# Performance work log

Measured on AMD Instinct MI355X. Metric: run time of the kernel, lower is better.

The kernel has to match this reference:

```python
import math
import jax
import jax.numpy as jnp
from jax import lax
import numpy as np

D_MODEL = 2048
BATCH = 4
SEQ = 2048
DEPTH = 1
DEC_BATCH = 128
DEC_SEQ = 8
PAST_LEN = 2048
PAGE_SIZE = 128

A_HEADS = 8
A_KV_GROUPS = 2
A_HPG = A_HEADS // A_KV_GROUPS
A_HEAD_DIM = D_MODEL // 16
A_WIDTH = A_HEADS * A_HEAD_DIM
A_KV_WIDTH = A_KV_GROUPS * A_HEAD_DIM
CMP_BLOCK = 32
CMP_STRIDE = 16
SLC_BLOCK = 64
N_SELECT = 16
WINDOW = 512
QUERY_BLOCK = 128
B_HEADS = 8
B_KEY_DIM = D_MODEL // 16
B_VAL_DIM = D_MODEL // 16
B_WIDTH = B_HEADS * B_VAL_DIM
HGRN_CHUNK = 64
MIX_WIDTH = A_WIDTH + B_WIDTH
REL_BUCKETS = 32
REL_MAX_DIST = 128
EPS = 1e-6
IN_SPLITS = (A_WIDTH, 6 * A_KV_WIDTH, 3 * A_HEADS, A_WIDTH, B_HEADS * B_KEY_DIM, B_HEADS * B_KEY_DIM, B_WIDTH, B_WIDTH)


def _rms_norm(x, g):
    xf = x.astype(jnp.float32)
    y = xf * lax.rsqrt(jnp.mean(xf * xf, axis=-1, keepdims=True) + EPS)
    return (y * g.astype(jnp.float32)).astype(x.dtype)


def _masked_softmax(logits, mask):
    z = jnp.where(mask, logits.astype(jnp.float32), -jnp.inf)
    m = jnp.max(z, axis=-1, keepdims=True)
    m = jnp.where(jnp.isfinite(m), m, 0.0)
    e = jnp.where(mask, jnp.exp(z - m), 0.0)
    s = jnp.sum(e, axis=-1, keepdims=True)
    return e / jnp.where(s > 0, s, 1.0)


def _rel_bucket(dist):
    n = jnp.maximum(dist, 0)
    exact = REL_BUCKETS // 2
    scale = (REL_BUCKETS - exact) / math.log(REL_MAX_DIST / exact)
    large = exact + (jnp.log(jnp.maximum(n, exact).astype(jnp.float32) / exact) * scale).astype(jnp.int32)
    return jnp.where(n < exact, n, jnp.minimum(large, REL_BUCKETS - 1))


def _cmp_to_slc(n_cmp, n_slc):
    c0 = jnp.arange(n_cmp)[:, None] * CMP_STRIDE
    s0 = jnp.arange(n_slc)[None, :] * SLC_BLOCK
    ov = jnp.minimum(c0 + CMP_BLOCK, s0 + SLC_BLOCK) - jnp.maximum(c0, s0)
    return jnp.maximum(ov, 0).astype(jnp.float32) / CMP_STRIDE


def _nsa_sparse_seq(q, kv_cmp, kv_slc, qpos, w_cmp_k, w_cmp_v, pe_k, pe_v, g_k_cmp, rel_bias):
    t, g, hpg, dh = q.shape
    length = kv_cmp.shape[0]
    bias_g = rel_bias.reshape(REL_BUCKETS, g, hpg)
    n_cmp = (length - CMP_BLOCK) // CMP_STRIDE + 1
    starts = jnp.arange(n_cmp) * CMP_STRIDE
    blk = kv_cmp[starts[:, None] + jnp.arange(CMP_BLOCK)[None, :]]
    k_c = jnp.einsum('clgd,lde->cge', blk[:, :, 0] + pe_k[:, None, :], w_cmp_k.reshape(CMP_BLOCK, dh, dh))
    v_c = jnp.einsum('clgd,lde->cge', blk[:, :, 1] + pe_v[:, None, :], w_cmp_v.reshape(CMP_BLOCK, dh, dh))
    k_c = _rms_norm(k_c, g_k_cmp)
    dist_c = qpos[:, None] - (starts + CMP_BLOCK - 1)[None, :]
    bias_c = jnp.transpose(bias_g[_rel_bucket(dist_c)], (0, 2, 3, 1))
    logit_c = jnp.einsum('tghd,cgd->tghc', q, k_c).astype(jnp.float32) + bias_c
    p_c = _masked_softmax(logit_c, (dist_c >= 0)[:, None, None, :])
    o_c = jnp.einsum('tghc,cgd->tghd', p_c.astype(v_c.dtype), v_c)
    n_slc = -(-length // SLC_BLOCK)
    score = jnp.einsum('tghc,cj->tgj', p_c, _cmp_to_slc(n_cmp, n_slc))
    blk_id = jnp.arange(n_slc)[None, :]
    cur = (qpos // SLC_BLOCK)[:, None]
    valid = (blk_id * SLC_BLOCK <= qpos[:, None])[:, None, :]
    forced = ((blk_id == 0) | (blk_id == cur) | (blk_id == cur - 1))[:, None, :]
    score = jnp.where(valid, jnp.where(forced, jnp.inf, score), -jnp.inf)
    n_sel = min(N_SELECT, n_slc)
    _, sel = lax.top_k(score, n_sel)
    sel_ok = jnp.take_along_axis(jnp.broadcast_to(valid, score.shape), sel, axis=-1)
    pad = n_slc * SLC_BLOCK - length
    kv_b = jnp.pad(kv_slc, ((0, pad), (0, 0), (0, 0), (0, 0))).reshape(n_slc, SLC_BLOCK, 2, g, dh)
    k_blk = jnp.transpose(kv_b[:, :, 0], (2, 0, 1, 3))
    v_blk = jnp.transpose(kv_b[:, :, 1], (2, 0, 1, 3))
    g_idx = jnp.arange(g)[None, :, None]
    offs = jnp.arange(SLC_BLOCK)
    qb = math.gcd(t, QUERY_BLOCK)
    nb = t // qb

    def sel_block(args):
        q_blk, sel_blk, ok_blk, pos_blk = args
        k_g = k_blk[g_idx, sel_blk]
        v_g = v_blk[g_idx, sel_blk]
        dist = pos_blk[:, None, None, None] - (sel_blk[..., None] * SLC_BLOCK + offs)
        mask = ((dist >= 0) & ok_blk[..., None]).reshape(qb, g, 1, n_sel * SLC_BLOCK)
        bias = jnp.moveaxis(bias_g[_rel_bucket(dist), g_idx[..., None]], -1, 2)
        logit = jnp.einsum('qghd,qgnkd->qghnk', q_blk, k_g).astype(jnp.float32) + bias
        p = _masked_softmax(logit.reshape(qb, g, hpg, n_sel * SLC_BLOCK), mask)
        return jnp.einsum('qghm,qgmd->qghd', p.astype(v_g.dtype), v_g.reshape(qb, g, n_sel * SLC_BLOCK, dh))

    o_s = lax.map(sel_block, (q.reshape(nb, qb, g, hpg, dh), sel.reshape(nb, qb, g, n_sel),
                              sel_ok.reshape(nb, qb, g, n_sel), qpos.reshape(nb, qb)))
    return o_c, o_s.reshape(t, g, hpg, dh)


def _window_attn(q, kv, qpos, kpos, rel_bias):
    g, hpg = q.shape[3], q.shape[4]
    dist = qpos[:, :, None] - kpos[:, None, :]
    mask = (dist >= 0) & (dist <= WINDOW) & (kpos[:, None, :] >= 0)
    bias = jnp.transpose(rel_bias.reshape(REL_BUCKETS, g, hpg)[_rel_bucket(dist)], (0, 3, 4, 1, 2))
    logit = jnp.einsum('nbqghd,nbkgd->nbghqk', q, kv[:, :, :, 0]).astype(jnp.float32) + bias[None]
    p = _masked_softmax(logit, mask[None, :, None, None])
    return jnp.einsum('nbghqk,nbkgd->nbqghd', p.astype(kv.dtype), kv[:, :, :, 1])


def _prompt_window(q, kv_win, rel_bias):
    n, t = q.shape[0], q.shape[1]
    qb = math.gcd(t, QUERY_BLOCK)
    nb = t // qb
    kv_pad = jnp.pad(kv_win, ((0, 0), (WINDOW, 0), (0, 0), (0, 0), (0, 0)))
    idx = (jnp.arange(nb) * qb)[:, None] + jnp.arange(WINDOW + qb)[None, :]
    o = _window_attn(q.reshape((n, nb, qb) + q.shape[2:]), kv_pad[:, idx],
                     jnp.arange(t).reshape(nb, qb), idx - WINDOW, rel_bias)
    return o.reshape(q.shape), kv_win[:, -min(WINDOW, t):]


def _sample_window(q, kv_win, buf, past_len, rel_bias):
    kv_all = jnp.concatenate([buf, kv_win], axis=1)
    wb, t = buf.shape[1], q.shape[1]
    qpos = (past_len + jnp.arange(t))[None]
    kpos = (past_len - wb + jnp.arange(wb + t))[None]
    o = _window_attn(q[:, None], kv_all[:, None], qpos, kpos, rel_bias)[:, 0]
    return o, kv_all[:, -min(WINDOW, wb + t):]


def _hgrn2(q, k, v, log_f, s0):
    n, t, h, dk = q.shape
    dv = v.shape[-1]
    c = math.gcd(t, HGRN_CHUNK)
    nc = t // c

    def chunks(a):
        return jnp.moveaxis(a.astype(jnp.float32).reshape((n, nc, c) + a.shape[2:]), 1, 0)

    tri = jnp.tril(jnp.ones((c, c), bool))[None, :, :, None, None]

    def step(s, xs):
        qc, kc, vc, lf = xs
        b = jnp.cumsum(lf, axis=1)
        decay = jnp.exp(jnp.where(tri, b[:, :, None] - b[:, None, :], -jnp.inf))
        att = jnp.einsum('nthk,ntshk,nshk->nths', qc, decay, kc)
        o = jnp.einsum('nths,nshv->nthv', att, vc) + jnp.einsum('nthk,nhkv->nthv', qc * jnp.exp(b), s)
        b_last = b[:, -1]
        s = jnp.exp(b_last)[..., None] * s + jnp.einsum('nshk,nshv->nhkv', kc * jnp.exp(b_last[:, None] - b), vc)
        return s, o

    s, o = lax.scan(step, s0.astype(jnp.float32), (chunks(q), chunks(k), chunks(v), chunks(log_f)))
    return jnp.moveaxis(o, 0, 1).reshape(n, t, h, dv), s


def _project(x, g_norm, w_in, g_q, g_k_slc, g_k_win, lb):
    n, t, _ = x.shape
    g, hpg, dh = A_KV_GROUPS, A_HPG, A_HEAD_DIM
    h = _rms_norm(x, g_norm)
    cuts = np.cumsum(IN_SPLITS)[:-1].tolist()
    q_a, kv_raw, gate, z_a, q_b, f_b, i_b, z_b = jnp.split(h @ w_in, cuts, axis=-1)
    q_a = _rms_norm(q_a.reshape(n, t, g, hpg, dh), g_q) * (dh ** -0.5)
    kv_raw = kv_raw.reshape(n, t, 3, 2, g, dh)
    kv_cmp = kv_raw[:, :, 0]
    kv_slc = jnp.stack([_rms_norm(kv_raw[:, :, 1, 0], g_k_slc), kv_raw[:, :, 1, 1]], axis=2)
    kv_win = jnp.stack([_rms_norm(kv_raw[:, :, 2, 0], g_k_win), kv_raw[:, :, 2, 1]], axis=2)
    gate = jax.nn.sigmoid(gate.astype(jnp.float32)).reshape(n, t, 3, g, hpg)
    f = lb + (1.0 - lb) * jax.nn.sigmoid(f_b.astype(jnp.float32))
    shp = (n, t, B_HEADS, B_KEY_DIM)
    return (q_a, kv_cmp, kv_slc, kv_win, gate, z_a, q_b.reshape(shp), (1.0 - f).reshape(shp),
            i_b.reshape(n, t, B_HEADS, B_VAL_DIM), jnp.log(f).reshape(shp), z_b)


def _combine(x, gate, o_c, o_s, o_w, z_a, o_h, z_b, g_o, w_out):
    n, t, _ = x.shape
    gt = gate[..., None]
    o_a = (gt[:, :, 0] * o_c + gt[:, :, 1] * o_s + gt[:, :, 2] * o_w).reshape(n, t, A_WIDTH).astype(x.dtype) * jax.nn.silu(z_a)
    o_b = _rms_norm(o_h, g_o).reshape(n, t, B_WIDTH).astype(x.dtype) * jax.nn.silu(z_b)
    return x + jnp.concatenate([o_a, o_b], axis=-1) @ w_out


def setup_inputs(seed: int = 0) -> dict:
    key = jax.random.key(seed)
    k = jax.random.split(key, 22)
    n_pages = PAST_LEN // PAGE_SIZE
    n_used = DEC_BATCH * n_pages
    n_pool = n_used + (n_used + 3) // 4
    wb = min(WINDOW, PAST_LEN)
    g, dh = A_KV_GROUPS, A_HEAD_DIM
    n_in = sum(IN_SPLITS)

    def nrm(kk, shape, s=1.0):
        return s * jax.random.normal(kk, shape, jnp.float32)

    page_table = jax.random.permutation(k[6], n_pool)[:n_used].reshape(DEC_BATCH, n_pages).astype(jnp.int32)
    return {
        'x_prompt': nrm(k[0], (BATCH, SEQ, D_MODEL)),
        'x_sample': nrm(k[1], (DEC_BATCH, DEC_SEQ, D_MODEL)),
        'cache_kv_cmp': nrm(k[2], (DEPTH, n_pool, PAGE_SIZE, 2, g, dh)),
        'cache_kv_slc': nrm(k[3], (DEPTH, n_pool, PAGE_SIZE, 2, g, dh)),
        'cache_kv_win': nrm(k[4], (DEPTH, DEC_BATCH, wb, 2, g, dh)),
        'state_hgrn': nrm(k[5], (DEPTH, DEC_BATCH, B_HEADS, B_KEY_DIM, B_VAL_DIM), 0.5),
        'page_table': page_table,
        'g_norm': 1.0 + nrm(k[7], (DEPTH, D_MODEL), 0.02),
        'w_in': nrm(k[8], (DEPTH, D_MODEL, n_in), D_MODEL ** -0.5),
        'w_out': nrm(k[9], (DEPTH, MIX_WIDTH, D_MODEL), MIX_WIDTH ** -0.5),
        'g_q': 1.0 + nrm(k[10], (DEPTH, dh), 0.02),
        'g_k_slc': 1.0 + nrm(k[11], (DEPTH, dh), 0.02),
# ... rest of the reference not shown
```

## Files before the change

### kernel.hip

```cpp
#include <hip/hip_runtime.h>
#include <stdint.h>
#include <stdio.h>

#define XB_TMO      128
#define XB_XCNT(j)  (256  + 64 * (j))
#define XB_XSUB(j)  (1280 + 64 * (j))
#define XB_XGEN(j)  (2304 + 64 * (j))
#define XB_TOP      3328
#define XB_TOPGEN   3392
#define XCD_BAR_WORDS 3456
#define XB_SPIN_CAP (1u << 18)
#define LAS __attribute__((address_space(3)))

__device__ __forceinline__ unsigned xb_ld(unsigned* p)              { return __hip_atomic_load(p, __ATOMIC_RELAXED, __HIP_MEMORY_SCOPE_AGENT); }
__device__ __forceinline__ unsigned xb_add(unsigned* p, unsigned v) { return __hip_atomic_fetch_add(p, v, __ATOMIC_RELAXED, __HIP_MEMORY_SCOPE_AGENT); }
__device__ __forceinline__ unsigned xb_xcc_id() { return (unsigned)__builtin_amdgcn_s_getreg((3 << 11) | 20) & 0xFu; }
#define XB_SPIN(cond, bar) do { unsigned _sp = 0; while (cond) { __builtin_amdgcn_s_sleep(1); \
    if ((++_sp & 255u) == 0u) { if (xb_ld(&(bar)[XB_TMO])) break; if (_sp > XB_SPIN_CAP) { atomicAdd(&(bar)[XB_TMO], 1u); break; } } } } while (0)

struct XcdBarrier {
    unsigned* bar; unsigned x;
    volatile LAS unsigned* st;
};

__device__ __forceinline__ XcdBarrier xcd_barrier_post(unsigned* bar, volatile LAS unsigned* st) {
    XcdBarrier b; b.bar = bar; b.x = xb_xcc_id(); b.st = st;
    if (threadIdx.x == 0) (void)xb_add(&bar[XB_XCNT(b.x)], 1u);
    return b;
}
__device__ __forceinline__ void xcd_barrier_complete(unsigned* bar, unsigned x, unsigned& nloc, unsigned& nx) {
    const unsigned G = gridDim.x * gridDim.y * gridDim.z;
    unsigned sum, cnt, mine, sp = 0u;
    for (;;) {
        sum = 0u; cnt = 0u; mine = 0u;
#pragma unroll
        for (unsigned j = 0; j < 16; ++j) { const unsigned c = xb_ld(&bar[XB_XCNT(j)]); sum += c; cnt += (c > 0u) ? 1u : 0u; mine = (j == x) ? c : mine; }
        if (sum == G) break;
        __builtin_amdgcn_s_sleep(1);
        if ((++sp & 255u) == 0u) { if (xb_ld(&bar[XB_TMO])) break; if (sp > XB_SPIN_CAP) { atomicAdd(&bar[XB_TMO], 1u); break; } }
    }
    nloc = mine > 0u ? mine : 1u; nx = cnt > 0u ? cnt : 1u;
}
__device__ __forceinline__ void xcd_barrier(const XcdBarrier& b) {
    asm volatile("s_waitcnt vmcnt(0)" ::: "memory");
    __syncthreads();
    if (threadIdx.x == 0) {
        unsigned* bar = b.bar;
        __builtin_amdgcn_s_waitcnt(0);
        unsigned nloc = b.st[0], nx = b.st[1];
        if (nloc == 0u) { xcd_barrier_complete(bar, b.x, nloc, nx); b.st[0] = nloc; b.st[1] = nx; }
        const unsigned old = xb_add(&bar[XB_XSUB(b.x)], 1u);
        const unsigned gen = old / nloc;
        if (old + 1u == (gen + 1u) * nloc) {
            __builtin_amdgcn_fence(__ATOMIC_RELEASE, "agent");
            asm volatile("s_waitcnt vmcnt(0)" ::: "memory");
            const unsigned og = xb_add(&bar[XB_TOP], 1u);
            const unsigned tg = og / nx;
            if (og + 1u == (tg + 1u) * nx) xb_add(&bar[XB_TOPGEN], 1u);
            else XB_SPIN(xb_ld(&bar[XB_TOPGEN]) == tg, bar);
            __builtin_amdgcn_fence(__ATOMIC_ACQUIRE, "agent");
            xb_add(&bar[XB_XGEN(b.x)], 1u);
            asm volatile("s_waitcnt vmcnt(0)" ::: "memory");
        } else {
            XB_SPIN(xb_ld(&bar[XB_XGEN(b.x)]) == gen, bar);
            __builtin_amdgcn_fence(__ATOMIC_ACQUIRE, "agent");
            asm volatile("s_waitcnt vmcnt(0)" ::: "memory");
        }
    }
    __syncthreads();
}


namespace pg8 {
#define PG8_LAS __attribute__((address_space(3)))
typedef unsigned short bf16_t;
typedef short bf16x8 __attribute__((ext_vector_type(8)));
typedef float f32x4 __attribute__((ext_vector_type(4)));
typedef unsigned u32x4 __attribute__((ext_vector_type(4)));
constexpr int BM = 256, BK = 64, HALF = 128, HTB = HALF * BK * 2, STAGE_BYTES = 8 * HTB, NXCD = 8, WGM = 8;

__host__ __device__ __forceinline__ int lds_byte(int r, int c) { const int st = (r >> 4) * 2 + (c >> 5), rr = r & 15, cc = c & 31, ob = rr * 64 + cc * 2; return st * 1024 + (ob ^ (((ob >> 9) & 1) << 5)); }
__host__ __device__ __forceinline__ void stage_rc(int b, int& R, int& C) { const int st = b / 1024, sb = b % 1024, swz = sb ^ (((sb >> 9) & 1) << 5); R = (st >> 1) * 16 + swz / 64; C = (st & 1) * 32 + (swz % 64) / 2; }
__host__ __device__ __forceinline__ int perm32(int rho) { const int n = rho >> 4, i = rho & 15; return 8 * (i >> 2) + 4 * n + (i & 3); }

struct Unit { int pm, pn; };
struct Gemm { const bf16_t* A; const bf16_t* Bt; int M, N, K; };

struct StaticOrder {
    int nM, nN, nwg, G, c;
    __host__ __device__ void init(int M, int N, int G_, int c_) { nM = M / BM; nN = N / BM; nwg = nM * nN; G = G_; c = c_; }
    __host__ __device__ bool next(int i, Unit& u) const {
        const long L = (long)i * G + c; if (L >= nwg) return false;
        int wgid = (int)L; { const int q = nwg / NXCD, r = nwg % NXCD, xcd = wgid % NXCD, off = wgid / NXCD; wgid = (xcd < r ? xcd * (q + 1) : r * (q + 1) + (xcd - r) * q) + off; }
        const int nig = WGM * nN, gid = wgid / nig, fm = gid * WGM, gsz = (nM - fm) < WGM ? (nM - fm) : WGM;
        u.pm = fm + ((wgid % nig) % gsz); u.pn = (wgid % nig) / gsz; return true;
    }
    __device__ __forceinline__ void a_ready(const Unit&) const {}
    __device__ __forceinline__ void done(const Unit&) const {}
};

__device__ __forceinline__ unsigned cvt_pk_bf16(float lo, float hi) { unsigned r; asm volatile("v_cvt_pk_bf16_f32 %0, %1, %2" : "=v"(r) : "v"(lo), "v"(hi)); return r; }

struct EpiF32 {
    static constexpr bool PERM = false, AFTER_DRAIN = false;
    float* C; int ldc;
    __device__ __forceinline__ void operator()(const f32x4 (&acc)[2][2][4][2], const Unit& u, int wr, int wc, int fr, int fq) const {
        const int row0 = u.pm * BM + wr * 64 + fr, col0 = u.pn * BM + wc * 32 + 4 * fq;
#pragma unroll
        for (int ai = 0; ai < 2; ++ai)
#pragma unroll
            for (int m = 0; m < 4; ++m) { float* rowp = C + (size_t)(row0 + ai * HALF + m * 16) * ldc + col0;
#pragma unroll
                for (int bj = 0; bj < 2; ++bj)
#pragma unroll
                    for (int n = 0; n < 2; ++n) *(f32x4*)(rowp + bj * HALF + n * 16) = acc[ai][bj][m][n]; }
    }
};
struct EpiMix {
    static constexpr bool PERM = true, AFTER_DRAIN = false;
    float* F; bf16_t* H; int ldh;
    __device__ __forceinline__ void operator()(const f32x4 (&acc)[2][2][4][2], const Unit& u, int wr, int wc, int fr, int fq) const {
        const int row0 = u.pm * BM + wr * 64 + fr;
        if (u.pn < 12) {
            const int col0 = u.pn * BM + wc * 32 + 8 * fq;
#pragma unroll
            for (int ai = 0; ai < 2; ++ai)
#pragma unroll
                for (int m = 0; m < 4; ++m) { float* rowp = F + (size_t)(row0 + ai * HALF + m * 16) * 3072 + col0;
#pragma unroll
                    for (int bj = 0; bj < 2; ++bj) { *(f32x4*)(rowp + bj * HALF) = acc[ai][bj][m][0]; *(f32x4*)(rowp + bj * HALF + 4) = acc[ai][bj][m][1]; } }
        } else {
            const int col0 = (u.pn - 12) * BM + wc * 32 + 8 * fq;
#pragma unroll
            for (int ai = 0; ai < 2; ++ai)
#pragma unroll
                for (int m = 0; m < 4; ++m) { bf16_t* rowp = H + (size_t)(row0 + ai * HALF + m * 16) * ldh + col0;
#pragma unroll
                    for (int bj = 0; bj < 2; ++bj) { const f32x4 v0 = acc[ai][bj][m][0], v1 = acc[ai][bj][m][1];
                        u32x4 w; w.x = cvt_pk_bf16(v0[0], v0[1]); w.y = cvt_pk_bf16(v0[2], v0[3]); w.z = cvt_pk_bf16(v1[0], v1[1]); w.w = cvt_pk_bf16(v1[2], v1[3]);
                        *(u32x4*)(rowp + bj * HALF) = w; } }
        }
    }
};
#define PG8_RES_LD(q, dst, XROW) { const int ai_ = (q) >> 2, m_ = (q) & 3; const int r_ = row0 + ai_ * HALF + m_ * 16; const float* xr_ = (XROW) + col0; \
        dst[0] = *(const f32x4*)(xr_); dst[1] = *(const f32x4*)(xr_ + 16); dst[2] = *(const f32x4*)(xr_ + HALF); dst[3] = *(const f32x4*)(xr_ + HALF + 16); }
#define PG8_RES_ST(q, src) { const int ai_ = (q) >> 2, m_ = (q) & 3; const int r_ = row0 + ai_ * HALF + m_ * 16; float* rowp_ = C + (size_t)r_ * 2048 + col0; \
        *(f32x4*)(rowp_) = acc[ai_][0][m_][0] + src[0]; *(f32x4*)(rowp_ + 16) = acc[ai_][0][m_][1] + src[1]; \
        *(f32x4*)(rowp_ + HALF) = acc[ai_][1][m_][0] + src[2]; *(f32x4*)(rowp_ + HALF + 16) = acc[ai_][1][m_][1] + src[3]; }
#define PG8_RES_BODY(XROWF) \
        f32x4 xa0[4], xa1[4], xb0[4], xb1[4]; \
        PG8_RES_LD(0, xa0, XROWF(r_)) PG8_RES_LD(1, xa1, XROWF(r_)) PG8_RES_LD(2, xb0, XROWF(r_)) PG8_RES_LD(3, xb1, XROWF(r_)) \
        PG8_RES_ST(0, xa0) PG8_RES_ST(1, xa1) \
        PG8_RES_LD(4, xa0, XROWF(r_)) PG8_RES_LD(5, xa1, XROWF(r_)) \
        PG8_RES_ST(2, xb0) PG8_RES_ST(3, xb1) \
        PG8_RES_LD(6, xb0, XROWF(r_)) PG8_RES_LD(7, xb1, XROWF(r_)) \
        PG8_RES_ST(4, xa0) PG8_RES_ST(5, xa1) PG8_RES_ST(6, xb0) PG8_RES_ST(7, xb1)
struct EpiResF32 {
    static constexpr bool PERM = false, AFTER_DRAIN = false;
    float* C; const float* xp; const float* xs;
    __device__ __forceinline__ void operator()(const f32x4 (&acc)[2][2][4][2], const Unit& u, int wr, int wc, int fr, int fq) const {
        const int row0 = u.pm * BM + wr * 64 + fr, col0 = u.pn * BM + wc * 32 + 4 * fq;
#define PG8_XROW_A(r) ((r) < 8192 ? xp + (size_t)(r) * 2048 : xs + (size_t)((r) - 8192) * 2048)
// ... 329 lines not shown
                     w4 = __builtin_nontemporal_load(sw_ + i4), w5 = __builtin_nontemporal_load(sw_ + i5), w6 = __builtin_nontemporal_load(sw_ + i6), w7 = __builtin_nontemporal_load(sw_ + i7);
            __builtin_nontemporal_store(w0, dw_ + i0); __builtin_nontemporal_store(w1, dw_ + i1); __builtin_nontemporal_store(w2, dw_ + i2); __builtin_nontemporal_store(w3, dw_ + i3);
            __builtin_nontemporal_store(w4, dw_ + i4); __builtin_nontemporal_store(w5, dw_ + i5); __builtin_nontemporal_store(w6, dw_ + i6); __builtin_nontemporal_store(w7, dw_ + i7);
        }
#undef WC_IDX
    }
}

__device__ __forceinline__ void post_token(const Params& p, const int m, const float2 (&v)[20], const float gt, const int lane, const int l2,
                                           const float2 gq, const float2 gs, const float2 gwn) {
        float ss[20];
#pragma unroll
        for (int ch = 0; ch < 20; ++ch) ss[ch] = v[ch].x * v[ch].x + v[ch].y * v[ch].y;
#pragma unroll
        for (int o = 32; o >= 1; o >>= 1) {
#pragma unroll
            for (int ch = 0; ch < 20; ++ch) ss[ch] += __shfl_xor(ss[ch], o, 64);
        }
#pragma unroll
        for (int ch = 0; ch < 8; ++ch) {
            const float r = rsqrtf(ss[ch] * (1.0f / 128) + EPS) * 0.08838834764831845f;
            *(unsigned*)&p.Qb[(size_t)m * 1024 + ch * 128 + l2] = pk2(v[ch].x * r * gq.x, v[ch].y * r * gq.y);
        }
#pragma unroll
        for (int c = 0; c < 12; ++c) {
            const int br = c >> 2, kv = (c >> 1) & 1, gg = c & 1;
            float2 w = v[8 + c];
            if (br >= 1 && kv == 0) {
                const float r = rsqrtf(ss[8 + c] * (1.0f / 128) + EPS);
                const float2 gk = (br == 1) ? gs : gwn;
                w.x *= r * gk.x; w.y *= r * gk.y;
            }
            const int sub = (c & 3) * 128 + l2;
            if (m < MP) {
                const int b = m >> 11, t = m & 2047;
                if (br >= 1)
                    *(unsigned*)&p.KVb[((((size_t)((br - 1) * 2 + kv) * 4 + b) * 2 + gg) * 2048 + t) * 128 + l2] = pk2(w.x, w.y);
                if (br == 0) *(float2*)&p.out[O_CMP_P + (size_t)m * 512 + sub] = w;
                else if (br == 1) *(float2*)&p.out[O_SLC_P + (size_t)m * 512 + sub] = w;
                else if (t >= 1536) *(float2*)&p.out[O_WIN_P + ((size_t)b * 512 + (t - 1536)) * 512 + sub] = w;
            } else {
                const int j = m - MP;
                if (br == 0) *(float2*)&p.out[O_CMP_S + (size_t)j * 512 + sub] = w;
                else if (br == 1) *(float2*)&p.out[O_SLC_S + (size_t)j * 512 + sub] = w;
                else *(float2*)&p.out[O_WIN_S + ((size_t)(j >> 3) * 512 + 504 + (j & 7)) * 512 + sub] = w;
            }
        }
        if (lane < 24) p.GATE[(size_t)m * 24 + lane] = sigmoidf_(gt);
}

__device__ __forceinline__ void ph_post(const Params& p, int bid, int nb) {
    const int lane = threadIdx.x & 63, wave = threadIdx.x >> 6;
    const int gw = bid * 8 + wave, ngw = nb * 8;
    const int l2 = lane * 2;
    const float2 gq = *(const float2*)&p.g_q[l2], gs = *(const float2*)&p.g_k_slc[l2], gwn = *(const float2*)&p.g_k_win[l2];
    for (int m = gw; m < M; m += 2 * ngw) {
        const int m1 = m + ngw;
        const bool has1 = m1 < M;
        const bf16_t* row0 = p.PH + (size_t)m * LDH;
        const bf16_t* row1 = p.PH + (size_t)(has1 ? m1 : m) * LDH;
        float2 v0[20], v1[20];
#pragma unroll
        for (int ch = 0; ch < 20; ++ch) {
            const int col = (ch < 8 ? C_QA + ch * 128 : C_KV + (ch - 8) * 128) + l2;
            const unsigned u0 = *(const unsigned*)&row0[col], u1 = *(const unsigned*)&row1[col];
            v0[ch] = make_float2(bflo(u0), bfhi(u0)); v1[ch] = make_float2(bflo(u1), bfhi(u1));
        }
        const float gt0 = (lane < 24) ? bflo((unsigned)row0[C_GATE + lane]) : 0.f, gt1 = (lane < 24) ? bflo((unsigned)row1[C_GATE + lane]) : 0.f;
        post_token(p, m, v0, gt0, lane, l2, gq, gs, gwn);
        if (has1) post_token(p, m1, v1, gt1, lane, l2, gq, gs, gwn);
    }
}

__device__ __forceinline__ void ph_cmp_mfma(const Params& p, int limit, bool early_stop, unsigned char* smem, int maxu = 1 << 30) {
    typedef pg8::bf16x8 bf16x8;
    typedef pg8::f32x4 f32x4;
    const int tid = threadIdx.x, lane = tid & 63, wid = tid >> 6, wm = wid >> 2, wn = wid & 3, fr = lane & 15, fq = lane >> 4;
    const int arow0 = tid >> 5, apc = tid & 31;
    const int brow0 = tid >> 4, bpc = tid & 15;
    float* Cs = (float*)smem;
    unsigned char* bufA = smem;
    unsigned char* bufB = smem + 32768;
    volatile int* s_u = (volatile int*)(smem + LDS_STAGE + 32);
    for (int nu = 0;; ++nu) {
        __syncthreads();
        if (tid == 0) {
            int uu = limit;
            if (nu < maxu && !(early_stop && __hip_atomic_load(&p.ctr[64], __ATOMIC_RELAXED, __HIP_MEMORY_SCOPE_AGENT) != 0u)) {
                uu = (int)__hip_atomic_fetch_add(&p.ctr[0], 1u, __ATOMIC_RELAXED, __HIP_MEMORY_SCOPE_AGENT);
                if (uu >= limit && limit < NSEQ * 4) {
                    (void)__hip_atomic_fetch_sub(&p.ctr[0], 1u, __ATOMIC_RELAXED, __HIP_MEMORY_SCOPE_AGENT);
                    uu = limit;
                }
            }
            *s_u = uu;
        }
        __syncthreads();
        const int u = *s_u;
        if (u >= limit) break;
        const int n = (u < 512) ? 4 + (u >> 2) : ((u - 512) >> 2);
        const int g = (u >> 1) & 1, kvsel = u & 1;
        const float* abase[8]; size_t lstride;
        if (n >= 4) {
            lstride = 512;
#pragma unroll
            for (int j = 0; j < 8; ++j) {
                const int ar = arow0 + 16 * j;
                const int page = p.page_table[(n - 4) * 16 + (ar >> 3)];
                abase[j] = p.cache_cmp + ((((size_t)page * 128 + 16 * (ar & 7)) * 2 + kvsel) * 2 + g) * 128 + apc * 4;
            }
        } else {
            lstride = LDH / 2;
#pragma unroll
            for (int j = 0; j < 8; ++j)
                abase[j] = (const float*)(p.PH + ((size_t)n * 2048 + 16 * (arow0 + 16 * j)) * LDH + C_KV + kvsel * 256 + g * 128 + (apc & ~1) * 4);
        }
        const bool a16 = (n < 4);
        const bf16_t* bbase = p.Wc_t + ((size_t)kvsel * 256 + brow0) * 2048 + bpc * 8;
        f32x4 acc[4][4];
#pragma unroll
        for (int m = 0; m < 4; ++m)
#pragma unroll
            for (int q = 0; q < 4; ++q) acc[m][q] = (f32x4){0.f, 0.f, 0.f, 0.f};
        f32x4 ra[8]; pg8::u32x4 rb[8];
#pragma unroll
        for (int j = 0; j < 8; ++j) {
            ra[j] = __builtin_nontemporal_load((const f32x4*)abase[j]);
            rb[j] = *(const pg8::u32x4*)(bbase + (size_t)32 * j * 2048);
        }
        for (int ss = 0; ss < 16; ++ss) {
#pragma unroll
            for (int j = 0; j < 8; ++j) {
                const int ar = arow0 + 16 * j, br = brow0 + 32 * j;
                if (a16) { if (!(apc & 1)) *(f32x4*)(bufA + ar * 256 + ((((unsigned)apc >> 1) ^ (unsigned)(ar & 15)) << 4)) = ra[j]; }
                else *(uint2*)(bufA + ar * 256 + ((((unsigned)apc >> 1) ^ (unsigned)(ar & 15)) << 4) + 8 * (apc & 1)) =
                    make_uint2(pk2(ra[j][0], ra[j][1]), pk2(ra[j][2], ra[j][3]));
                *(pg8::u32x4*)(bufB + br * 256 + (((unsigned)bpc ^ (unsigned)(br & 15)) << 4)) = rb[j];
            }
            __syncthreads();
            if (ss + 1 < 16) {
#pragma unroll
                for (int j = 0; j < 8; ++j) {
                    ra[j] = __builtin_nontemporal_load((const f32x4*)(abase[j] + (size_t)(ss + 1) * lstride));
                    rb[j] = *(const pg8::u32x4*)(bbase + (size_t)32 * j * 2048 + (ss + 1) * 128);
                }
            }
#pragma unroll
            for (int sub = 0; sub < 4; ++sub) {
                bf16x8 Af[4], Bf[4];
#pragma unroll
                for (int m = 0; m < 4; ++m) {
                    const int r = wm * 64 + 16 * m + fr;
                    Af[m] = *(const bf16x8*)(bufA + r * 256 + (((unsigned)(4 * sub + fq) ^ (unsigned)(r & 15)) << 4));
                }
#pragma unroll
                for (int q = 0; q < 4; ++q) {
                    const int r = wn * 64 + 16 * q + fr;
                    Bf[q] = *(const bf16x8*)(bufB + r * 256 + (((unsigned)(4 * sub + fq) ^ (unsigned)(r & 15)) << 4));
                }
#pragma unroll
                for (int m = 0; m < 4; ++m)
#pragma unroll
                    for (int q = 0; q < 4; ++q)
                        acc[m][q] = __builtin_amdgcn_mfma_f32_16x16x32_bf16(Bf[q], Af[m], acc[m][q], 0, 0, 0);
            }
            __syncthreads();
        }
        __syncthreads();
#pragma unroll
        for (int m = 0; m < 4; ++m)
#pragma unroll
            for (int q = 0; q < 4; ++q)
                *(f32x4*)(Cs + (wm * 64 + 16 * m + fr) * 260 + wn * 64 + 16 * q + 4 * fq) = acc[m][q];
        __syncthreads();
        {
            float pb0 = 0.f, pb1 = 0.f;
            for (int l = 0; l < 32; ++l) {
                pb0 += p.PEB[(kvsel * 32 + l) * 128 + lane];
                pb1 += p.PEB[(kvsel * 32 + l) * 128 + lane + 64];
            }
            bf16_t* dst = (kvsel ? p.VCb : p.KCb) + ((size_t)(n * 2 + g) * 128) * 128;
            const float g0 = p.g_k_cmp[lane], g1 = p.g_k_cmp[lane + 64];
            for (int c = wid; c < 128; c += 8) {
                float v0 = 0.f, v1 = 0.f;
                if (c < NCMP) {
                    v0 = Cs[c * 260 + lane] + Cs[(c + 1) * 260 + 128 + lane] + pb0;
                    v1 = Cs[c * 260 + lane + 64] + Cs[(c + 1) * 260 + 192 + lane] + pb1;
                    if (kvsel == 0) {
                        const float ss = wave_sum(v0 * v0 + v1 * v1);
                        const float rr = rsqrtf(ss * (1.0f / 128) + EPS);
                        v0 *= rr * g0; v1 *= rr * g1;
                    }
                }
                const unsigned pk = pk2(v0, v1);
                dst[c * 128 + lane] = (bf16_t)(pk & 0xffffu);
                dst[c * 128 + lane + 64] = (bf16_t)(pk >> 16);
            }
        }
        __syncthreads();
    }
}

__device__ __forceinline__ unsigned fvsw(int row) { return (unsigned)(((row & 3) << 2) | (((row >> 2) & 1) << 1) | ((row >> 3) & 1)); }

__device__ __forceinline__ void ph_cmp_attn_mfma(const Params& p, int bid, int nb, unsigned char* smem) {
    typedef pg8::bf16x8 bf16x8;
    typedef pg8::f32x4 f32x4;
    typedef short s16x4 __attribute__((ext_vector_type(4)));
    const int tid = threadIdx.x, lane = tid & 63, wid = tid >> 6, fr = lane & 15, fq = lane >> 4, hl = fr & 3;
    unsigned char* Kb = smem;
    unsigned char* Vb = smem + 32768;
    float* bt = (float*)(smem + 65536);
    float* sA = (float*)(smem + 65536 + 2048);
    float* sB = sA + 1024;
    float* skey = sB + 1024;
    unsigned long long* smask = (unsigned long long*)(skey + 32 * 36);
    for (int it = bid; it < 512 + 256; it += nb) {
        int n, g, m0, qpos0, ntok;
        if (it < 512) { const int bg = it >> 6; n = bg >> 1; g = bg & 1; const int qt = it & 63; m0 = n * 2048 + qt * 32; qpos0 = qt * 32; ntok = 32; }
        else { const int j = it - 512; const int sq = j >> 1; g = j & 1; n = 4 + sq; m0 = MP + sq * 8; qpos0 = 2048; ntok = 8; }
        const int tl = (ntok == 32) ? 4 * wid + (fr >> 2) : 4 * (wid & 1) + (fr >> 2);
        const bool wr = (ntok == 32) || (wid < 2);
        const int m = m0 + tl, tq = qpos0 + tl;
        __syncthreads();
        bf16x8 Qf[4];
        {
            const int row = tid >> 2;
            const bf16_t* kc = p.KCb + ((size_t)(n * 2 + g) * 128 + row) * 128;
            const bf16_t* vc = p.VCb + ((size_t)(n * 2 + g) * 128 + row) * 128;
            pg8::u32x4 kk[4], vk[4];
#pragma unroll
            for (int jj = 0; jj < 4; ++jj) {
                const unsigned ch = (unsigned)((tid & 3) * 4 + jj);
                kk[jj] = *(const pg8::u32x4*)(kc + ch * 8);
                vk[jj] = *(const pg8::u32x4*)(vc + ch * 8);
            }
            const float btv = p.rel_bias[rel_bucket(tid & 127) * 8 + g * 4 + (tid >> 7)];
            const bf16_t* qp = p.Qb + (size_t)m * 1024 + (g * 4 + hl) * 128 + 8 * fq;
#pragma unroll
            for (int sx = 0; sx < 4; ++sx) Qf[sx] = *(const bf16x8*)(qp + 32 * sx);
            asm volatile("" : "+v"(kk[0]), "+v"(kk[1]), "+v"(kk[2]), "+v"(kk[3]), "+v"(vk[0]), "+v"(vk[1]), "+v"(vk[2]), "+v"(vk[3]) :: "memory");
            bt[tid] = btv;
            if (tid < 32) smask[tid] = 0ull;
#pragma unroll
            for (int jj = 0; jj < 4; ++jj) {
                const unsigned ch = (unsigned)((tid & 3) * 4 + jj);
                *(pg8::u32x4*)(Kb + row * 256 + ((ch ^ (unsigned)(row & 15)) << 4)) = kk[jj];
                *(pg8::u32x4*)(Vb + row * 256 + ((ch ^ fvsw(row)) << 4)) = vk[jj];
            }
        }
        __syncthreads();
        f32x4 S[8];
#pragma unroll
        for (int nt = 0; nt < 8; ++nt) {
            const int r = 16 * nt + fr;
            S[nt] = (f32x4){0.f, 0.f, 0.f, 0.f};
#pragma unroll
            for (int sx = 0; sx < 4; ++sx) {
                const bf16x8 Kf = *(const bf16x8*)(Kb + r * 256 + (((unsigned)(4 * sx + fq) ^ (unsigned)(r & 15)) << 4));
                S[nt] = __builtin_amdgcn_mfma_f32_16x16x32_bf16(Kf, Qf[sx], S[nt], 0, 0, 0);
            }
        }
        float tmax = -INFINITY;
#pragma unroll
        for (int nt = 0; nt < 8; ++nt)
#pragma unroll
            for (int i = 0; i < 4; ++i) {
                const int c = 16 * nt + 4 * fq + i;
                const int dist = tq - (16 * c + 31);
                const bool valid = dist >= 0 && c < NCMP;
                const float bias = bt[hl * 128 + (dist < 0 ? 0 : (dist > 127 ? 127 : dist))];
                const float sv = valid ? S[nt][i] + bias : -INFINITY;
                S[nt][i] = sv;
                tmax = fmaxf(tmax, sv);
            }
        tmax = fmaxf(tmax, __shfl_xor(tmax, 16, 64));
        tmax = fmaxf(tmax, __shfl_xor(tmax, 32, 64));
        const bool dead = (tmax == -INFINITY);
        float psum = 0.f;
#pragma unroll
        for (int nt = 0; nt < 8; ++nt)
#pragma unroll
            for (int i = 0; i < 4; ++i) {
                const float pv = dead ? 0.f : __expf(S[nt][i] - tmax);
                S[nt][i] = pv;
                psum += pv;
            }
        psum += __shfl_xor(psum, 16, 64);
        psum += __shfl_xor(psum, 32, 64);
        const float inv = psum > 0.f ? 1.0f / psum : 0.f;
#pragma unroll
        for (int nt = 0; nt < 8; ++nt) { S[nt][0] *= inv; S[nt][1] *= inv; S[nt][2] *= inv; S[nt][3] *= inv; }
#pragma unroll
        for (int nt = 0; nt < 8; ++nt) {
            float av = 2.f * (S[nt][0] + S[nt][1] + S[nt][2]) + S[nt][3];
            float bv = S[nt][3];
            av += __shfl_xor(av, 1, 64); av += __shfl_xor(av, 2, 64);
            bv += __shfl_xor(bv, 1, 64); bv += __shfl_xor(bv, 2, 64);
            if (hl == 0 && wr) { sA[tl * 32 + 4 * nt + fq] = av; sB[tl * 32 + 4 * nt + fq] = bv; }
        }
        f32x4 O[8];
#pragma unroll
        for (int c = 0; c < 8; ++c) O[c] = (f32x4){0.f, 0.f, 0.f, 0.f};
#pragma unroll
        for (int ks = 0; ks < 4; ++ks) {
            union { unsigned u[4]; bf16x8 v; } cv;
            cv.u[0] = pk2(S[2 * ks][0], S[2 * ks][1]); cv.u[1] = pk2(S[2 * ks][2], S[2 * ks][3]);
            cv.u[2] = pk2(S[2 * ks + 1][0], S[2 * ks + 1][1]); cv.u[3] = pk2(S[2 * ks + 1][2], S[2 * ks + 1][3]);
            const bf16x8 Pf = cv.v;
#pragma unroll
            for (int c = 0; c < 8; ++c) {
                const int r0 = 32 * ks + 4 * fq + (fr >> 2), r1 = r0 + 16;
                const unsigned ch = (unsigned)(2 * c + ((fr & 3) >> 1));
                const s16x4 a0 = __builtin_amdgcn_ds_read_tr16_b64_v4i16((__attribute__((address_space(3))) s16x4*)(Vb + r0 * 256 + ((ch ^ fvsw(r0)) << 4) + 8 * (fr & 1)));
                const s16x4 a1 = __builtin_amdgcn_ds_read_tr16_b64_v4i16((__attribute__((address_space(3))) s16x4*)(Vb + r1 * 256 + ((ch ^ fvsw(r1)) << 4) + 8 * (fr & 1)));
                const bf16x8 Vf = {a0[0], a0[1], a0[2], a0[3], a1[0], a1[1], a1[2], a1[3]};
                O[c] = __builtin_amdgcn_mfma_f32_16x16x32_bf16(Vf, Pf, O[c], 0, 0, 0);
            }
        }
        if (wr) {
            bf16_t* op = p.OC + (size_t)m * 1024 + (g * 4 + hl) * 128 + 4 * fq;
#pragma unroll
            for (int c = 0; c < 8; ++c) *(uint2*)(op + 16 * c) = make_uint2(pk2(O[c][0], O[c][1]), pk2(O[c][2], O[c][3]));
        }
        __syncthreads();
        const int tokl = tid >> 4, jb = 2 * (tid & 15);
        const bool active = tokl < ntok;
        const int cur = (qpos0 + tokl) >> 6;
#pragma unroll
        for (int e = 0; e < 2; ++e) {
            const int j = jb + e;
            const float scv = sA[tokl * 32 + j] + (j > 0 ? sB[tokl * 32 + j - 1] : 0.f);
            const bool valid = j <= cur;
            const bool forced = (j == 0) || (j == cur) || (j == cur - 1);
            skey[tokl * 36 + j] = (active && valid) ? (forced ? INFINITY : scv) : -INFINITY;
        }
        if ((tid & 15) == 0) skey[tokl * 36 + 32] = (ntok == 8) ? INFINITY : -INFINITY;
        __syncthreads();
        const int nslc = (ntok == 32) ? 32 : 33;
#pragma unroll
        for (int e = 0; e < 2; ++e) {
            const int j = jb + e;
            const float key = skey[tokl * 36 + j];
            int rank = 0;
            for (int j2 = 0; j2 < nslc; ++j2) {
                const float k2 = skey[tokl * 36 + j2];
                rank += (k2 > key) || (k2 == key && j2 < j);
            }
            if (active && rank < 16 && j <= cur) atomicOr(&smask[tokl], 1ull << j);
        }
        if (ntok == 8 && active && (tid & 15) == 0) atomicOr(&smask[tokl], 1ull << 32);
        __syncthreads();
        if (tid < ntok) p.SEL[(m0 + tid) * 2 + g] = smask[tid];
    }
}


template <int BR>
__device__ __forceinline__ void ph_attn_prompt(const Params& p, int bid, int nb, unsigned char* smem, unsigned* qctr = nullptr) {
    typedef pg8::bf16x8 bf16x8;
    typedef pg8::f32x4 f32x4;
    typedef short s16x4 __attribute__((ext_vector_type(4)));
    const int tid = threadIdx.x, lane = tid & 63, wid = tid >> 6, fr = lane & 15, fq = lane >> 4, hl = fr & 3;
    float* bt = (float*)(smem + 65536);
    const int srow = tid >> 4, spc = tid & 15;
    const unsigned ksw = (unsigned)(srow & 15), vsw = fvsw(srow);
    for (int pi = q_next(qctr, -1, bid, nb, smem); pi < 256; pi = q_next(qctr, pi, bid, nb, smem)) {
        const int bg = pi >> 5, b = bg >> 1, g = bg & 1, a = pi & 31;
        __syncthreads();
        bt[tid] = p.rel_bias[rel_bucket(tid & 127) * 8 + g * 4 + (tid >> 7)];
        float b31 = p.rel_bias[31 * 8 + g * 4 + hl];
        const bf16_t* Kg = p.KVb + ((((size_t)(BR * 2 + 0) * 4 + b) * 2 + g) * 2048) * 128;
        const bf16_t* Vg = p.KVb + ((((size_t)(BR * 2 + 1) * 4 + b) * 2 + g) * 2048) * 128;
        bf16_t* Og = (BR == 0) ? p.OS : p.OW;
        for (int half = 0; half < 2; ++half) {
            const int qt = half ? 63 - a : a, t0 = qt * 32;
            const int tq = t0 + 4 * wid + (fr >> 2);
            const int m = b * 2048 + tq;
            bf16x8 Qf[4];
            {
                const bf16_t* qp = p.Qb + (size_t)m * 1024 + (g * 4 + hl) * 128 + 8 * fq;
#pragma unroll
                for (int sx = 0; sx < 4; ++sx) Qf[sx] = *(const bf16x8*)(qp + 32 * sx);
            }
            unsigned selmask = (BR == 0) ? (unsigned)p.SEL[m * 2 + g] : 0u;
            const int jhi = (t0 + 31) >> 6;
            const int jlo = (BR == 0) ? 0 : ((t0 - 512) > 0 ? ((t0 - 512) >> 6) : 0);
            f32x4 O[8];
#pragma unroll
            for (int c = 0; c < 8; ++c) O[c] = (f32x4){0.f, 0.f, 0.f, 0.f};
            float mrun = -INFINITY, lrun = 0.f;
            typedef pg8::u32x4 u32x4;
            u32x4 kr[2][2], vr[2][2];
#pragma unroll
            for (int par = 0; par < 2; ++par) {
                {
                    const int jl = (jlo + par <= jhi) ? jlo + par : jhi;
                    const bf16_t* kp = Kg + ((size_t)jl * 64 + srow) * 128 + spc * 8;
                    const bf16_t* vp = Vg + ((size_t)jl * 64 + srow) * 128 + spc * 8;
                    kr[par][0] = *(const u32x4*)kp; kr[par][1] = *(const u32x4*)(kp + 32 * 128);
                    vr[par][0] = *(const u32x4*)vp; vr[par][1] = *(const u32x4*)(vp + 32 * 128);
                }
            }
            asm volatile("" : "+v"(Qf[0]), "+v"(Qf[1]), "+v"(Qf[2]), "+v"(Qf[3]), "+v"(b31), "+v"(selmask) :: "memory");
            __syncthreads();
            for (int jj = jlo; jj <= jhi; jj += 2) {
#pragma unroll
              for (int par = 0; par < 2; ++par) {
                const int j = jj + par;
                if (j > jhi) break;
                unsigned char* Kb = smem + par * 32768;
                unsigned char* Vb = Kb + 16384;
                *(u32x4*)(Kb + srow * 256 + (((unsigned)spc ^ ksw) << 4)) = kr[par][0];
                *(u32x4*)(Kb + (srow + 32) * 256 + (((unsigned)spc ^ ksw) << 4)) = kr[par][1];
                *(u32x4*)(Vb + srow * 256 + (((unsigned)spc ^ vsw) << 4)) = vr[par][0];
                *(u32x4*)(Vb + (srow + 32) * 256 + (((unsigned)spc ^ vsw) << 4)) = vr[par][1];
                __syncthreads();
                {
                    const int jn = (j + 2 <= jhi) ? j + 2 : jhi;
                    const bf16_t* kp = Kg + ((size_t)jn * 64 + srow) * 128 + spc * 8;
                    const bf16_t* vp = Vg + ((size_t)jn * 64 + srow) * 128 + spc * 8;
                    kr[par][0] = *(const u32x4*)kp; kr[par][1] = *(const u32x4*)(kp + 32 * 128);
                    vr[par][0] = *(const u32x4*)vp; vr[par][1] = *(const u32x4*)(vp + 32 * 128);
                }
                const int kbase = j * 64;
                f32x4 S[4];
#pragma unroll
                for (int nt = 0; nt < 4; ++nt) {
                    const int r = 16 * nt + fr;
                    S[nt] = (f32x4){0.f, 0.f, 0.f, 0.f};
#pragma unroll
                    for (int sx = 0; sx < 4; ++sx) {
                        const bf16x8 Kf = *(const bf16x8*)(Kb + r * 256 + (((unsigned)(4 * sx + fq) ^ (unsigned)(r & 15)) << 4));
                        S[nt] = __builtin_amdgcn_mfma_f32_16x16x32_bf16(Kf, Qf[sx], S[nt], 0, 0, 0);
                    }
                }
                const bool far = (t0 - (kbase + 63)) >= 113;
                const bool selok = (BR == 0) ? (((selmask >> j) & 1u) != 0u) : true;
                float tmax = -INFINITY;
                if (far && (BR == 0 || (t0 + 31 - kbase) <= 512)) {
                    const float add = selok ? b31 : -INFINITY;
#pragma unroll
                    for (int nt = 0; nt < 4; ++nt)
#pragma unroll
                        for (int i = 0; i < 4; ++i) { const float sv = S[nt][i] + add; S[nt][i] = sv; tmax = fmaxf(tmax, sv); }
                } else {
#pragma unroll
                for (int nt = 0; nt < 4; ++nt)
#pragma unroll
                    for (int i = 0; i < 4; ++i) {
                        const int dist = tq - (kbase + 16 * nt + 4 * fq + i);
                        bool valid = selok && dist >= 0;
                        if (BR == 1) valid = valid && dist <= 512;
                        const float bias = far ? b31 : bt[hl * 128 + (dist < 0 ? 0 : (dist > 127 ? 127 : dist))];
                        const float sv = valid ? S[nt][i] + bias : -INFINITY;
                        S[nt][i] = sv;
                        tmax = fmaxf(tmax, sv);
                    }
                }
                tmax = fmaxf(tmax, __shfl_xor(tmax, 16, 64));
                tmax = fmaxf(tmax, __shfl_xor(tmax, 32, 64));
                const float mnew = fmaxf(mrun, tmax);
                const bool dead = (mnew == -INFINITY);
                const float scale = (mrun == -INFINITY) ? 0.f : __expf(mrun - mnew);
                float psum = 0.f;
#pragma unroll
                for (int nt = 0; nt < 4; ++nt)
#pragma unroll
                    for (int i = 0; i < 4; ++i) {
                        const float pv = dead ? 0.f : __expf(S[nt][i] - mnew);
                        S[nt][i] = pv;
                        psum += pv;
                    }
                lrun = lrun * scale + psum;
                mrun = mnew;
#pragma unroll
                for (int c = 0; c < 8; ++c) { O[c][0] *= scale; O[c][1] *= scale; O[c][2] *= scale; O[c][3] *= scale; }
                bf16x8 Pf[2];
#pragma unroll
                for (int ks = 0; ks < 2; ++ks) {
                    union { unsigned u[4]; bf16x8 v; } cv;
                    cv.u[0] = pk2(S[2 * ks][0], S[2 * ks][1]); cv.u[1] = pk2(S[2 * ks][2], S[2 * ks][3]);
                    cv.u[2] = pk2(S[2 * ks + 1][0], S[2 * ks + 1][1]); cv.u[3] = pk2(S[2 * ks + 1][2], S[2 * ks + 1][3]);
                    Pf[ks] = cv.v;
                }
#pragma unroll
                for (int c = 0; c < 8; ++c)
#pragma unroll
                    for (int ks = 0; ks < 2; ++ks) {
                        const int r0 = 32 * ks + 4 * fq + (fr >> 2), r1 = r0 + 16;
                        const unsigned ch = (unsigned)(2 * c + ((fr & 3) >> 1));
                        const s16x4 v0 = __builtin_amdgcn_ds_read_tr16_b64_v4i16((__attribute__((address_space(3))) s16x4*)(Vb + r0 * 256 + ((ch ^ fvsw(r0)) << 4) + 8 * (fr & 1)));
                        const s16x4 v1 = __builtin_amdgcn_ds_read_tr16_b64_v4i16((__attribute__((address_space(3))) s16x4*)(Vb + r1 * 256 + ((ch ^ fvsw(r1)) << 4) + 8 * (fr & 1)));
                        const bf16x8 Vf = {v0[0], v0[1], v0[2], v0[3], v1[0], v1[1], v1[2], v1[3]};
                        O[c] = __builtin_amdgcn_mfma_f32_16x16x32_bf16(Vf, Pf[ks], O[c], 0, 0, 0);
                    }
              }
            }
            float l = lrun + __shfl_xor(lrun, 16, 64);
            l += __shfl_xor(l, 32, 64);
            const float inv = l > 0.f ? 1.0f / l : 0.f;
            bf16_t* op = Og + (size_t)m * 1024 + (g * 4 + hl) * 128 + 4 * fq;
#pragma unroll
            for (int c = 0; c < 8; ++c)
                *(uint2*)(op + 16 * c) = make_uint2(pk2(O[c][0] * inv, O[c][1] * inv), pk2(O[c][2] * inv, O[c][3] * inv));
        }
    }
}


template <int BR>
__device__ __forceinline__ void ph_attn_sample(const Params& p, int bid, int nb, unsigned char* smem, unsigned* qctr = nullptr) {
    typedef pg8::bf16x8 bf16x8;
    typedef pg8::f32x4 f32x4;
    typedef short s16x4 __attribute__((ext_vector_type(4)));
    const int tid = threadIdx.x, lane = tid & 63, wid = tid >> 6, fr = lane & 15, fq = lane >> 4, hl = fr & 3;
    const int mt = wid & 1, kh = (wid >> 1) & 1, dh = wid >> 2;
    float* bt = (float*)(smem + 65536);
    float* mrg = (float*)(smem + 65536 + 2048);
    int* pgs = (int*)(smem + 65536 + 2048 + 36864);
    const int srow = tid >> 5, spc = tid & 31;
    const unsigned ksw = (unsigned)(srow & 15), vsw = fvsw(srow);
    for (int it = q_next(qctr, -1, bid, nb, smem); it < 256; it = q_next(qctr, it, bid, nb, smem)) {
        const int s = __builtin_amdgcn_readfirstlane(it >> 1), g = __builtin_amdgcn_readfirstlane(it & 1);
        __syncthreads();
        bt[tid] = p.rel_bias[rel_bucket(tid & 127) * 8 + g * 4 + (tid >> 7)];
        if (BR == 0) { if (tid < 16) pgs[tid] = p.page_table[s * 16 + tid]; __syncthreads(); }
        float b31 = p.rel_bias[31 * 8 + g * 4 + hl];
        const int ti = 4 * mt + (fr >> 2);
        const int m = MP + s * 8 + ti;
        const int tq = (BR == 0) ? 2048 + ti : 512 + ti;
        bf16x8 Qf[4];
        {
            const bf16_t* qp = p.Qb + (size_t)m * 1024 + (g * 4 + hl) * 128 + 8 * fq;
#pragma unroll
            for (int sx = 0; sx < 4; ++sx) Qf[sx] = *(const bf16x8*)(qp + 32 * sx);
        }
        unsigned long long selmask = 0ull, tmask;
        if (BR == 0) {
            selmask = p.SEL[m * 2 + g];
            unsigned long long om = p.SEL[(MP + s * 8 + (lane & 7)) * 2 + g];
            om |= __shfl_xor(om, 1, 64); om |= __shfl_xor(om, 2, 64); om |= __shfl_xor(om, 4, 64);
            tmask = om;
        } else tmask = 0x1ffull;
        asm volatile("" : "+v"(Qf[0]), "+v"(Qf[1]), "+v"(Qf[2]), "+v"(Qf[3]), "+v"(b31), "+v"(selmask) :: "memory");
        auto rowptr = [&](int j, int jj) -> const float* {
            const int r = 64 * j + srow + 16 * jj;
            if (BR == 0) {
                if (r < 2048) {
                    const int page = pgs[j >> 1];
                    return p.cache_slc + (((size_t)page * 128 + (r & 127)) * 4 + g) * 128;
                }
                if (r < 2056) return p.out + O_SLC_S + ((size_t)s * 8 + (r - 2048)) * 512 + g * 128;
                return nullptr;
            } else {
                if (r < 512) return p.cache_win + (((size_t)s * 512 + r) * 4 + g) * 128;
                if (r < 520) return p.out + O_WIN_S + ((size_t)s * 512 + 504 + (r - 512)) * 512 + g * 128;
                return nullptr;
            }
        };
        f32x4 O[4];
#pragma unroll
        for (int c = 0; c < 4; ++c) O[c] = (f32x4){0.f, 0.f, 0.f, 0.f};
        float mrun = -INFINITY, lrun = 0.f;
        f32x4 kx[2][4], vx[2][4];
        int jt[2];
        unsigned rowok[2];
#define GLD_NT(dst, ptr) asm volatile("global_load_dwordx4 %0, %1, off nt" : "=v"(dst) : "v"(ptr) : "memory")
#define LOAD_ROWS(j, par) do { rowok[par] = 0u; _Pragma("unroll") for (int jj_ = 0; jj_ < 4; ++jj_) { const float* rp_ = rowptr(j, jj_); \
            if (rp_) rowok[par] |= 1u << jj_; else rp_ = p.cache_win; \
            GLD_NT(kx[par][jj_], rp_ + spc * 4); GLD_NT(vx[par][jj_], rp_ + 256 + spc * 4); } } while (0)
#pragma unroll
        for (int par = 0; par < 2; ++par) {
            jt[par] = __builtin_amdgcn_readfirstlane(tmask ? (int)__builtin_ctzll(tmask) : -1);
            tmask &= tmask - 1;
            rowok[par] = 0u;
            if (jt[par] >= 0) LOAD_ROWS(jt[par], par);
            else {
#pragma unroll
                for (int jj_ = 0; jj_ < 4; ++jj_) { kx[par][jj_] = (f32x4){0.f, 0.f, 0.f, 0.f}; vx[par][jj_] = (f32x4){0.f, 0.f, 0.f, 0.f}; }
            }
        }
        __syncthreads();
        bool more = true;
        while (more) {
#pragma unroll
          for (int par = 0; par < 2; ++par) {
            const int j = jt[par];
            if (j < 0) { more = false; break; }
            unsigned char* Kb = smem + par * 32768;
            unsigned char* Vb = Kb + 16384;
            if (jt[par ^ 1] >= 0) asm volatile("s_waitcnt vmcnt(8)" ::: "memory"); else asm volatile("s_waitcnt vmcnt(0)" ::: "memory");
            asm volatile("" : "+v"(kx[par][0]), "+v"(kx[par][1]), "+v"(kx[par][2]), "+v"(kx[par][3]), "+v"(vx[par][0]), "+v"(vx[par][1]), "+v"(vx[par][2]), "+v"(vx[par][3]) :: "memory");
            {
                const unsigned kof = ((((unsigned)spc >> 1) ^ ksw) << 4) + 8u * ((unsigned)spc & 1u);
                const unsigned vof = ((((unsigned)spc >> 1) ^ vsw) << 4) + 8u * ((unsigned)spc & 1u);
#pragma unroll
                for (int jj_ = 0; jj_ < 4; ++jj_) {
                    const bool ok = (rowok[par] >> jj_) & 1u;
                    const uint2 kw = ok ? make_uint2(pk2(kx[par][jj_][0], kx[par][jj_][1]), pk2(kx[par][jj_][2], kx[par][jj_][3])) : make_uint2(0u, 0u);
                    const uint2 vw = ok ? make_uint2(pk2(vx[par][jj_][0], vx[par][jj_][1]), pk2(vx[par][jj_][2], vx[par][jj_][3])) : make_uint2(0u, 0u);
                    *(uint2*)(Kb + (srow + 16 * jj_) * 256 + kof) = kw;
                    *(uint2*)(Vb + (srow + 16 * jj_) * 256 + vof) = vw;
                }
            }
            __syncthreads();
            jt[par] = __builtin_amdgcn_readfirstlane(tmask ? (int)__builtin_ctzll(tmask) : -1);
            tmask &= tmask - 1;
            if (jt[par] >= 0) LOAD_ROWS(jt[par], par);
            const int kbase = j * 64 + 32 * kh;
            f32x4 S[2];
#pragma unroll
            for (int nt = 0; nt < 2; ++nt) {
                const int r = 32 * kh + 16 * nt + fr;
                S[nt] = (f32x4){0.f, 0.f, 0.f, 0.f};
#pragma unroll
                for (int sx = 0; sx < 4; ++sx) {
                    const bf16x8 Kf = *(const bf16x8*)(Kb + r * 256 + (((unsigned)(4 * sx + fq) ^ (unsigned)(r & 15)) << 4));
                    S[nt] = __builtin_amdgcn_mfma_f32_16x16x32_bf16(Kf, Qf[sx], S[nt], 0, 0, 0);
                }
            }
            const int q0 = (BR == 0) ? 2048 : 512;
            const bool far = (q0 - (j * 64 + 63)) >= 113;
            const bool selok = (BR == 0) ? (((selmask >> j) & 1ull) != 0ull) : true;
// ... 459 lines not shown
```

Before: 0.9996 ms.

## Prefetch work units, hoist bias sums, split window items, batch sample loads

The GEMM group-M swizzle width drops from 8 to 4. In the compressed-branch MFMA loop, the PEB position-bias sums and the gate loads are computed once per block into LDS instead of once per unit, and the atomic that takes the next work unit is issued early so its latency overlaps the epilogue. The prompt window-attention phase splits each item into two half-items to balance load across blocks. The sample-attention phase issues its global loads (rel_bias, page table, SEL) before the LDS stores so their latencies overlap. The result is more queue atomics and more LDS use, plus a risk that the new LDS offset overlaps other buffers.

```diff
diff --git a/kernel.hip b/kernel.hip
--- a/kernel.hip
+++ b/kernel.hip
@@ -77,7 +77,7 @@
 typedef short bf16x8 __attribute__((ext_vector_type(8)));
 typedef float f32x4 __attribute__((ext_vector_type(4)));
 typedef unsigned u32x4 __attribute__((ext_vector_type(4)));
-constexpr int BM = 256, BK = 64, HALF = 128, HTB = HALF * BK * 2, STAGE_BYTES = 8 * HTB, NXCD = 8, WGM = 8;
+constexpr int BM = 256, BK = 64, HALF = 128, HTB = HALF * BK * 2, STAGE_BYTES = 8 * HTB, NXCD = 8, WGM = 4;
 
 __host__ __device__ __forceinline__ int lds_byte(int r, int c) { const int st = (r >> 4) * 2 + (c >> 5), rr = r & 15, cc = c & 31, ob = rr * 64 + cc * 2; return st * 1024 + (ob ^ (((ob >> 9) & 1) << 5)); }
 __host__ __device__ __forceinline__ void stage_rc(int b, int& R, int& C) { const int st = b / 1024, sb = b % 1024, swz = sb ^ (((sb >> 9) & 1) << 5); R = (st >> 1) * 16 + swz / 64; C = (st & 1) * 32 + (swz % 64) / 2; }
@@ -573,19 +573,23 @@
     unsigned char* bufA = smem;
     unsigned char* bufB = smem + 32768;
     volatile int* s_u = (volatile int*)(smem + LDS_STAGE + 32);
+    float* pbs = (float*)(smem + 134144);
+    if (tid < 256) {
+        float a_ = 0.f;
+#pragma unroll
+        for (int l = 0; l < 32; ++l) a_ += p.PEB[((tid >> 7) * 32 + l) * 128 + (tid & 127)];
+        pbs[tid] = a_;
+    }
+    const float g0 = p.g_k_cmp[lane], g1 = p.g_k_cmp[lane + 64];
+#define CMP_TAKE(NU, tk_, uu_) { tk_ = false; uu_ = limit; \
+        if (tid == 0 && (NU) < maxu && !(early_stop && __hip_atomic_load(&p.ctr[64], __ATOMIC_RELAXED, __HIP_MEMORY_SCOPE_AGENT) != 0u)) { \
+            uu_ = (int)__hip_atomic_fetch_add(&p.ctr[0], 1u, __ATOMIC_RELAXED, __HIP_MEMORY_SCOPE_AGENT); tk_ = true; } }
+#define CMP_PUBLISH(tk_, uu_) { if (tid == 0) { \
+            if (tk_ && uu_ >= limit && limit < NSEQ * 4) {   \
+                (void)__hip_atomic_fetch_sub(&p.ctr[0], 1u, __ATOMIC_RELAXED, __HIP_MEMORY_SCOPE_AGENT); uu_ = limit; } \
+            *s_u = uu_; } }
+    { bool tk0; int uu0; CMP_TAKE(0, tk0, uu0) CMP_PUBLISH(tk0, uu0) }
     for (int nu = 0;; ++nu) {
-        __syncthreads();
-        if (tid == 0) {
-            int uu = limit;
-            if (nu < maxu && !(early_stop && __hip_atomic_load(&p.ctr[64], __ATOMIC_RELAXED, __HIP_MEMORY_SCOPE_AGENT) != 0u)) {
-                uu = (int)__hip_atomic_fetch_add(&p.ctr[0], 1u, __ATOMIC_RELAXED, __HIP_MEMORY_SCOPE_AGENT);
-                if (uu >= limit && limit < NSEQ * 4) {
-                    (void)__hip_atomic_fetch_sub(&p.ctr[0], 1u, __ATOMIC_RELAXED, __HIP_MEMORY_SCOPE_AGENT);
-                    uu = limit;
-                }
-            }
-            *s_u = uu;
-        }
         __syncthreads();
         const int u = *s_u;
         if (u >= limit) break;
@@ -658,6 +662,8 @@
             __syncthreads();
         }
         __syncthreads();
+        bool tkn; int uun;
+        CMP_TAKE(nu + 1, tkn, uun)
 #pragma unroll
         for (int m = 0; m < 4; ++m)
 #pragma unroll
@@ -665,13 +671,8 @@
                 *(f32x4*)(Cs + (wm * 64 + 16 * m + fr) * 260 + wn * 64 + 16 * q + 4 * fq) = acc[m][q];
         __syncthreads();
         {
-            float pb0 = 0.f, pb1 = 0.f;
-            for (int l = 0; l < 32; ++l) {
-                pb0 += p.PEB[(kvsel * 32 + l) * 128 + lane];
-                pb1 += p.PEB[(kvsel * 32 + l) * 128 + lane + 64];
-            }
+            const float pb0 = pbs[kvsel * 128 + lane], pb1 = pbs[kvsel * 128 + lane + 64];
             bf16_t* dst = (kvsel ? p.VCb : p.KCb) + ((size_t)(n * 2 + g) * 128) * 128;
-            const float g0 = p.g_k_cmp[lane], g1 = p.g_k_cmp[lane + 64];
             for (int c = wid; c < 128; c += 8) {
                 float v0 = 0.f, v1 = 0.f;
                 if (c < NCMP) {
@@ -688,8 +689,11 @@
                 dst[c * 128 + lane + 64] = (bf16_t)(pk >> 16);
             }
         }
-        __syncthreads();
-    }
+        CMP_PUBLISH(tkn, uun)
+        __syncthreads();
+    }
+#undef CMP_TAKE
+#undef CMP_PUBLISH
 }
 
 __device__ __forceinline__ unsigned fvsw(int row) { return (unsigned)(((row & 3) << 2) | (((row >> 2) & 1) << 1) | ((row >> 3) & 1)); }
@@ -856,7 +860,9 @@
     float* bt = (float*)(smem + 65536);
     const int srow = tid >> 4, spc = tid & 15;
     const unsigned ksw = (unsigned)(srow & 15), vsw = fvsw(srow);
-    for (int pi = q_next(qctr, -1, bid, nb, smem); pi < 256; pi = q_next(qctr, pi, bid, nb, smem)) {
+    constexpr int NITEM = (BR == 1) ? 512 : 256;
+    for (int pq = q_next(qctr, -1, bid, nb, smem); pq < NITEM; pq = q_next(qctr, pq, bid, nb, smem)) {
+        const int pi = (BR == 1) ? (pq >> 1) : pq;
         const int bg = pi >> 5, b = bg >> 1, g = bg & 1, a = pi & 31;
         __syncthreads();
         bt[tid] = p.rel_bias[rel_bucket(tid & 127) * 8 + g * 4 + (tid >> 7)];
@@ -864,7 +870,7 @@
         const bf16_t* Kg = p.KVb + ((((size_t)(BR * 2 + 0) * 4 + b) * 2 + g) * 2048) * 128;
         const bf16_t* Vg = p.KVb + ((((size_t)(BR * 2 + 1) * 4 + b) * 2 + g) * 2048) * 128;
         bf16_t* Og = (BR == 0) ? p.OS : p.OW;
-        for (int half = 0; half < 2; ++half) {
+        for (int half = (BR == 1) ? (pq & 1) : 0; half < ((BR == 1) ? (pq & 1) + 1 : 2); ++half) {
             const int qt = half ? 63 - a : a, t0 = qt * 32;
             const int tq = t0 + 4 * wid + (fr >> 2);
             const int m = b * 2048 + tq;
@@ -1015,8 +1021,8 @@
     for (int it = q_next(qctr, -1, bid, nb, smem); it < 256; it = q_next(qctr, it, bid, nb, smem)) {
         const int s = __builtin_amdgcn_readfirstlane(it >> 1), g = __builtin_amdgcn_readfirstlane(it & 1);
         __syncthreads();
-        bt[tid] = p.rel_bias[rel_bucket(tid & 127) * 8 + g * 4 + (tid >> 7)];
-        if (BR == 0) { if (tid < 16) pgs[tid] = p.page_table[s * 16 + tid]; __syncthreads(); }
+        const float btv = p.rel_bias[rel_bucket(tid & 127) * 8 + g * 4 + (tid >> 7)];
+        const int pgv = (BR == 0) ? p.page_table[s * 16 + (tid & 15)] : 0;
         float b31 = p.rel_bias[31 * 8 + g * 4 + hl];
         const int ti = 4 * mt + (fr >> 2);
         const int m = MP + s * 8 + ti;
@@ -1027,10 +1033,14 @@
 #pragma unroll
             for (int sx = 0; sx < 4; ++sx) Qf[sx] = *(const bf16x8*)(qp + 32 * sx);
         }
-        unsigned long long selmask = 0ull, tmask;
+        unsigned long long selmask = 0ull, tmask, om = 0ull;
         if (BR == 0) {
             selmask = p.SEL[m * 2 + g];
-            unsigned long long om = p.SEL[(MP + s * 8 + (lane & 7)) * 2 + g];
+            om = p.SEL[(MP + s * 8 + (lane & 7)) * 2 + g];
+        }
+        bt[tid] = btv;
+        if (BR == 0) { if (tid < 16) pgs[tid] = pgv; __syncthreads(); }
+        if (BR == 0) {
             om |= __shfl_xor(om, 1, 64); om |= __shfl_xor(om, 2, 64); om |= __shfl_xor(om, 4, 64);
             tmask = om;
         } else tmask = 0x1ffull;
```

After: 992.7 us. About the same (-0.7%).
